# Kernel tuning notes

Hardware: AMD Instinct MI355X
Metric: run time of the kernel (lower is better)

## Reference

```python
"""Hybrid chunk-causal streaming-encoder trunk (YOCO-style dual path).

Layers 0..N_A_LAYERS-1: pre-RMSNorm S5 diagonal state-space mixer (64 groups of 16
channels, each driving a 64-dim complex-diagonal MIMO state, ZOH discretised,
associative scan over positions, Re(C s) + D u, GELU, GLU), then a SwiGLU FFN.
After the last S5 layer (including its FFN) one shared K/V is computed: RMSNorm,
then a single projection to [K1 | K2 | V] with partial rotary on K1/K2.
Layers N_A_LAYERS..DEPTH-1: pre-RMSNorm differential attention (own queries Q1/Q2,
learned lambda, per-head RMSNorm, (1 - lambda_init) scale, output projection)
reading the shared K/V under the block-causal chunk mask, then a SwiGLU FFN.
Final RMSNorm.

Input  x: (BATCH, SEQ, D_MODEL) float32.  Output: (BATCH, SEQ, D_MODEL).
"""
import math
import jax, jax.numpy as jnp
from jax import lax

D_MODEL = 1024
BATCH = 1
SEQ = 16384
DEPTH = 2

CHUNK = 64
N_A_LAYERS = DEPTH // 2
N_B_LAYERS = DEPTH - N_A_LAYERS
SSM_GROUP = 16
N_GROUPS = D_MODEL // SSM_GROUP
SSM_STATE = 64
DT_MIN = 1e-3
DT_MAX = 1e-1
N_HEADS = 8
HEAD_DIM = 64
V_DIM = 2 * HEAD_DIM
ROT_DIM = HEAD_DIM // 4
ROPE_THETA = 500000.0
Q_BLOCK = 128
LAMBDA_INIT_STD = 0.1
FFN_HIDDEN = ((8 * D_MODEL + 3 * 256 - 1) // (3 * 256)) * 256
EPS = 1e-6


def rmsnorm(x, g):
    xf = x.astype(jnp.float32)
    xf = xf * lax.rsqrt(jnp.mean(xf * xf, axis=-1, keepdims=True) + EPS)
    return (xf * g.astype(jnp.float32)).astype(x.dtype)


def apply_partial_rope(x, pos):
    half = ROT_DIM // 2
    inv_freq = ROPE_THETA ** (-jnp.arange(half, dtype=jnp.float32) * 2.0 / ROT_DIM)
    ang = pos.astype(jnp.float32)[:, None] * inv_freq[None, :]
    cos = jnp.cos(ang)[None, :, None, :]
    sin = jnp.sin(ang)[None, :, None, :]
    xf = x.astype(jnp.float32)
    x1 = xf[..., :half]
    x2 = xf[..., half:ROT_DIM]
    rest = xf[..., ROT_DIM:]
    return jnp.concatenate([x1 * cos - x2 * sin, x2 * cos + x1 * sin, rest], axis=-1)


def swiglu(hn, w1, w3, w2):
    return (jax.nn.silu(hn @ w1) * (hn @ w3)) @ w2


def _cdiag_combine(e1, e2):
    a1r, a1i, b1r, b1i = e1
    a2r, a2i, b2r, b2i = e2
    return (a2r * a1r - a2i * a1i,
            a2r * a1i + a2i * a1r,
            a2r * b1r - a2i * b1i + b2r,
            a2r * b1i + a2i * b1r + b2i)


def s5_mixer(u, lam_re, lam_im, log_dt, b_re, b_im, c_re, c_im, d_skip, w_glu):
    f32 = jnp.float32
    bsz, L, _ = u.shape
    uf = u.astype(f32)
    lr, li = lam_re.astype(f32), lam_im.astype(f32)
    dt = jnp.exp(log_dt.astype(f32))[:, None]
    mag = jnp.exp(lr * dt)
    abar_re, abar_im = mag * jnp.cos(li * dt), mag * jnp.sin(li * dt)
    nr, ni = abar_re - 1.0, abar_im
    den = lr * lr + li * li
    fr = (nr * lr + ni * li) / den
    fi = (ni * lr - nr * li) / den
    br, bi = b_re.astype(f32), b_im.astype(f32)
    bb_re = fr[..., None] * br - fi[..., None] * bi
    bb_im = fr[..., None] * bi + fi[..., None] * br
    ug = uf.reshape(bsz, L, N_GROUPS, SSM_GROUP)
    bu_re = jnp.einsum('blgc,gpc->blgp', ug, bb_re)
    bu_im = jnp.einsum('blgc,gpc->blgp', ug, bb_im)
    a_re = jnp.broadcast_to(abar_re, bu_re.shape)
    a_im = jnp.broadcast_to(abar_im, bu_im.shape)
    _, _, s_re, s_im = lax.associative_scan(_cdiag_combine, (a_re, a_im, bu_re, bu_im), axis=1)
    y = (jnp.einsum('blgp,gcp->blgc', s_re, c_re.astype(f32))
         - jnp.einsum('blgp,gcp->blgc', s_im, c_im.astype(f32)))
    y = y.reshape(bsz, L, D_MODEL) + d_skip.astype(f32) * uf
    z = jax.nn.gelu(y)
    za, zb = jnp.split(z @ w_glu.astype(f32), 2, axis=-1)
    return (za * jax.nn.sigmoid(zb)).astype(u.dtype)


def shared_kv(h, kv_norm_g, w_kv, pos):
    bsz, L, _ = h.shape
    kv = rmsnorm(h, kv_norm_g) @ w_kv
    hk = N_HEADS * HEAD_DIM
    k1 = kv[..., :hk].reshape(bsz, L, N_HEADS, HEAD_DIM)
    k2 = kv[..., hk:2 * hk].reshape(bsz, L, N_HEADS, HEAD_DIM)
    v = kv[..., 2 * hk:].reshape(bsz, L, N_HEADS, V_DIM).astype(jnp.float32)
    return apply_partial_rope(k1, pos), apply_partial_rope(k2, pos), v


def diff_attention(hn, k1, k2, v, w_q, lq1, lk1, lq2, lk2, subln_g, w_o, lam_init, pos):
    f32 = jnp.float32
    bsz, L, _ = hn.shape
    hq = N_HEADS * HEAD_DIM
    q = hn @ w_q
    q1 = apply_partial_rope(q[..., :hq].reshape(bsz, L, N_HEADS, HEAD_DIM), pos)
    q2 = apply_partial_rope(q[..., hq:].reshape(bsz, L, N_HEADS, HEAD_DIM), pos)
    lam = (jnp.exp(jnp.sum(lq1.astype(f32) * lk1.astype(f32)))
           - jnp.exp(jnp.sum(lq2.astype(f32) * lk2.astype(f32))) + lam_init)
    nblk = L // Q_BLOCK
    q1b = q1.reshape(bsz, nblk, Q_BLOCK, N_HEADS, HEAD_DIM).transpose(1, 0, 2, 3, 4)
    q2b = q2.reshape(bsz, nblk, Q_BLOCK, N_HEADS, HEAD_DIM).transpose(1, 0, 2, 3, 4)
    qpos = pos.reshape(nblk, Q_BLOCK)
    k_chunk = pos // CHUNK
    scale = HEAD_DIM ** -0.5

    def block(args):
        q1c, q2c, qp = args
        mask = (k_chunk[None, :] <= (qp // CHUNK)[:, None])[None, None]
        s1 = jnp.einsum('bqhd,bkhd->bhqk', q1c, k1) * scale
        s2 = jnp.einsum('bqhd,bkhd->bhqk', q2c, k2) * scale
        p1 = jax.nn.softmax(jnp.where(mask, s1, -jnp.inf), axis=-1)
        p2 = jax.nn.softmax(jnp.where(mask, s2, -jnp.inf), axis=-1)
        return jnp.einsum('bhqk,bkhe->bqhe', p1 - lam * p2, v)

    o = lax.map(block, (q1b, q2b, qpos))
    o = o.transpose(1, 0, 2, 3, 4).reshape(bsz, L, N_HEADS, V_DIM)
    o = rmsnorm(o, subln_g) * (1.0 - lam_init)
    return o.reshape(bsz, L, N_HEADS * V_DIM).astype(hn.dtype) @ w_o


def setup_inputs(seed: int = 0) -> dict:
    key = jax.random.key(seed)
    ks = jax.random.split(key, 32)
    f32 = jnp.float32
    D, F, G, P, C = D_MODEL, FFN_HIDDEN, N_GROUPS, SSM_STATE, SSM_GROUP
    nrm = lambda k, shape, s: jax.random.normal(k, shape, f32) * s
    x = jax.random.normal(ks[0], (BATCH, SEQ, D), f32)
    norm_mix_g = 1.0 + nrm(ks[1], (DEPTH, D), 0.02)
    norm_ffn_g = 1.0 + nrm(ks[2], (DEPTH, D), 0.02)
    ffn_w1 = nrm(ks[3], (DEPTH, D, F), D ** -0.5)
    ffn_w3 = nrm(ks[4], (DEPTH, D, F), D ** -0.5)
    ffn_w2 = nrm(ks[5], (DEPTH, F, D), F ** -0.5)
    ssm_lam_re = -0.5 + nrm(ks[6], (N_A_LAYERS, G, P), 0.01)
    ssm_lam_im = math.pi * jnp.arange(P, dtype=f32)[None, None, :] + nrm(ks[7], (N_A_LAYERS, G, P), 0.01)
    ssm_log_dt = jax.random.uniform(ks[8], (N_A_LAYERS, G), f32, math.log(DT_MIN), math.log(DT_MAX))
    ssm_b_re = nrm(ks[9], (N_A_LAYERS, G, P, C), (0.5 / C) ** 0.5)
    ssm_b_im = nrm(ks[10], (N_A_LAYERS, G, P, C), (0.5 / C) ** 0.5)
    ssm_c_re = nrm(ks[11], (N_A_LAYERS, G, C, P), (0.5 / P) ** 0.5)
    ssm_c_im = nrm(ks[12], (N_A_LAYERS, G, C, P), (0.5 / P) ** 0.5)
    ssm_d = nrm(ks[13], (N_A_LAYERS, D), 1.0)
    ssm_w_glu = nrm(ks[14], (N_A_LAYERS, D, 2 * D), D ** -0.5)
    kv_norm_g = 1.0 + nrm(ks[15], (D,), 0.02)
    w_kv = nrm(ks[16], (D, 2 * N_HEADS * HEAD_DIM + N_HEADS * V_DIM), D ** -0.5)
    attn_w_q = nrm(ks[17], (N_B_LAYERS, D, 2 * N_HEADS * HEAD_DIM), D ** -0.5)
    attn_lq1 = nrm(ks[18], (N_B_LAYERS, HEAD_DIM), LAMBDA_INIT_STD)
    attn_lk1 = nrm(ks[19], (N_B_LAYERS, HEAD_DIM), LAMBDA_INIT_STD)
    attn_lq2 = nrm(ks[20], (N_B_LAYERS, HEAD_DIM), LAMBDA_INIT_STD)
    attn_lk2 = nrm(ks[21], (N_B_LAYERS, HEAD_DIM), LAMBDA_INIT_STD)
    attn_subln_g = 1.0 + nrm(ks[22], (N_B_LAYERS, V_DIM), 0.02)
    attn_w_o = nrm(ks[23], (N_B_LAYERS, N_HEADS * V_DIM, D), (N_HEADS * V_DIM) ** -0.5)
    final_norm_g = 1.0 + nrm(ks[24], (D,), 0.02)
    return {"x": x, "norm_mix_g": norm_mix_g, "norm_ffn_g": norm_ffn_g,
            "ffn_w1": ffn_w1, "ffn_w3": ffn_w3, "ffn_w2": ffn_w2,
            "ssm_lam_re": ssm_lam_re, "ssm_lam_im": ssm_lam_im, "ssm_log_dt": ssm_log_dt,
            "ssm_b_re": ssm_b_re, "ssm_b_im": ssm_b_im, "ssm_c_re": ssm_c_re, "ssm_c_im": ssm_c_im,
            "ssm_d": ssm_d, "ssm_w_glu": ssm_w_glu, "kv_norm_g": kv_norm_g, "w_kv": w_kv,
            "attn_w_q": attn_w_q, "attn_lq1": attn_lq1, "attn_lk1": attn_lk1,
            "attn_lq2": attn_lq2, "attn_lk2": attn_lk2, "attn_subln_g": attn_subln_g,
            "attn_w_o": attn_w_o, "final_norm_g": final_norm_g}


def reference(x, norm_mix_g, norm_ffn_g, ffn_w1, ffn_w3, ffn_w2,
              ssm_lam_re, ssm_lam_im, ssm_log_dt, ssm_b_re, ssm_b_im, ssm_c_re, ssm_c_im,
              ssm_d, ssm_w_glu, kv_norm_g, w_kv,
              attn_w_q, attn_lq1, attn_lk1, attn_lq2, attn_lk2, attn_subln_g, attn_w_o,
              final_norm_g):
    L = x.shape[1]
    pos = jnp.arange(L, dtype=jnp.int32)
    h = x
    k1 = k2 = v = None
    for l in range(DEPTH):
        hn = rmsnorm(h, norm_mix_g[l])
        if l < N_A_LAYERS:
            h = h + s5_mixer(hn, ssm_lam_re[l], ssm_lam_im[l], ssm_log_dt[l],
                             ssm_b_re[l], ssm_b_im[l], ssm_c_re[l], ssm_c_im[l],
                             ssm_d[l], ssm_w_glu[l])
        else:
            if l == N_A_LAYERS:
                k1, k2, v = shared_kv(h, kv_norm_g, w_kv, pos)
            j = l - N_A_LAYERS
            lam_init = 0.8 - 0.6 * math.exp(-0.3 * l)
            h = h + diff_attention(hn, k1, k2, v, attn_w_q[j], attn_lq1[j], attn_lk1[j],
                                   attn_lq2[j], attn_lk2[j], attn_subln_g[j], attn_w_o[j],
                                   lam_init, pos)
        h = h + swiglu(rmsnorm(h, norm_ffn_g[l]), ffn_w1[l], ffn_w3[l], ffn_w2[l])
    return rmsnorm(h, final_norm_g)
```

## Files before the change

kernel.hip:

```cpp
#include <hip/hip_runtime.h>
#include <hip/hip_cooperative_groups.h>
#include <stdint.h>
#include <string.h>
#include <stdio.h>
namespace cg = cooperative_groups;

typedef unsigned short bf16_t;
typedef short bf16x8 __attribute__((ext_vector_type(8)));
typedef float f32x16 __attribute__((ext_vector_type(16)));
typedef float f32x4 __attribute__((ext_vector_type(4)));
typedef float f32x2 __attribute__((ext_vector_type(2)));
typedef unsigned u32x4 __attribute__((ext_vector_type(4)));
typedef unsigned u32x2 __attribute__((ext_vector_type(2)));

#define L_SEQ 16384
#define DM 1024
#define FFN 2816
#define NTHREADS 512
#ifndef REP_ATTN
#define REP_ATTN 1
#endif
#ifndef REP_UP
#define REP_UP 1
#endif
#define REP_GLU 1
#define REP_KVQ 1
#define REP_S5 1
#define REP_SLOC 1
#define REP_PREP 1
#define LDS_BYTES 139264
#define EPSV 1e-6f
#define LAM_INIT 0.35550906759096927f
#define QSCALE 0.18033688011112042f

static constexpr size_t MiB = 1024ull * 1024ull;
static constexpr size_t OFF_WGLU = 0;
static constexpr size_t OFF_WUP0 = 4 * MiB;
static constexpr size_t OFF_WDN0 = 15 * MiB;
static constexpr size_t OFF_WKVQ = 20 * MiB + MiB / 2;
static constexpr size_t OFF_WO = 26 * MiB + MiB / 2;
static constexpr size_t OFF_WUP1 = 28 * MiB + MiB / 2;
static constexpr size_t OFF_WDN1 = 39 * MiB + MiB / 2;
static constexpr size_t OFF_SSQ = 45 * MiB;
static constexpr size_t OFF_A64 = 49 * MiB;
static constexpr size_t OFF_BAR = 49 * MiB + MiB / 2;
static constexpr size_t OFF_A = 50 * MiB;
static constexpr size_t OFF_HN0 = OFF_A;
static constexpr size_t OFF_Z = OFF_A + 32 * MiB;
static constexpr size_t OFF_ACT = OFF_A;
static constexpr size_t OFF_K1 = OFF_A;
static constexpr size_t OFF_K2 = OFF_A + 16 * MiB;
static constexpr size_t OFF_VT = OFF_A + 32 * MiB;
static constexpr size_t OFF_Q1 = OFF_A + 64 * MiB;
static constexpr size_t OFF_Q2 = OFF_A + 80 * MiB;
static constexpr size_t OFF_B = 146 * MiB;
static constexpr size_t OFF_KT = OFF_B;
static constexpr size_t OFF_W1 = OFF_B + 4 * MiB;
static constexpr size_t OFF_W3 = OFF_B + 20 * MiB;
static constexpr size_t OFF_SLOC = OFF_B + 36 * MiB;
static constexpr size_t OFF_SPREV = OFF_B + 44 * MiB;
static constexpr size_t OFF_HB = OFF_B;
static constexpr size_t OFF_ON = OFF_B + 32 * MiB;

struct WJob { const float* src; bf16_t* dst; const float* gain; int K; int N; int ldsrc; int col0; int mode; int rowoff; float scale; int tile0; int ntn; int pad; };

struct Params {
    const float *x, *norm_mix_g, *norm_ffn_g, *ffn_w1, *ffn_w3, *ffn_w2;
    const float *lam_re, *lam_im, *log_dt, *b_re, *b_im, *c_re, *c_im, *ssm_d, *w_glu;
    const float *kv_norm_g, *w_kv, *w_q, *lq1, *lk1, *lq2, *lk2, *subln_g, *w_o, *final_g;
    float* out;
    char* ws;
    WJob jobs[12];
    int njobs; int ntiles_w;
};

__device__ __forceinline__ int get_tid(int wave_s) { int t = wave_s * 64 + (int)__builtin_amdgcn_mbcnt_hi(~0u, __builtin_amdgcn_mbcnt_lo(~0u, 0u)); asm volatile("" : "+v"(t)); return t; }
__device__ __forceinline__ unsigned pk_bf16(float lo, float hi) { unsigned r; asm("v_cvt_pk_bf16_f32 %0, %1, %2" : "=v"(r) : "v"(lo), "v"(hi)); return r; }
__device__ __forceinline__ float bf_lo(unsigned u) { return __uint_as_float(u << 16); }
__device__ __forceinline__ float bf_hi(unsigned u) { return __uint_as_float(u & 0xffff0000u); }
__device__ __forceinline__ float fast_rcp(float x) { return __builtin_amdgcn_rcpf(x); }
__device__ __forceinline__ float fast_exp2(float x) { return __builtin_amdgcn_exp2f(x); }
__device__ __forceinline__ float sigmoidf_(float x) { return fast_rcp(1.0f + fast_exp2(-1.4426950408889634f * x)); }
__device__ __forceinline__ float gelu_tanh(float x) {
    const float u = 0.7978845608028654f * x * (1.0f + 0.044715f * x * x);
    return x * fast_rcp(1.0f + fast_exp2(-2.8853900817779268f * u));
}

struct Seg { const bf16_t* W; long wrs; long wkhi; const bf16_t* X; long xrs; long xkhi; };

struct TileCtx { int wn, wm, lane; };

template <class Epi>
__device__ __forceinline__ void gemm_tile(const int wave_s, char* lds, const Seg s0, const int nk0_, const Seg s1, const int nk1_, Epi& epi) {
    int tid = get_tid(wave_s);
    const int lane = tid & 63;
    const int wn = wave_s >> 2, wm = wave_s & 3;
    const int lr = lane & 31, h = lane >> 5;
    const int nk0 = nk0_ * 2, nk1 = nk1_ * 2, nk = nk0 + nk1;
    const int cch = (lane & 3) ^ ((lane >> 4) & 3);
    const int row0 = wave_s * 32 + (lane >> 2);
    f32x16 acc[4][2];
#pragma unroll
    for (int a = 0; a < 4; ++a)
#pragma unroll
        for (int b = 0; b < 2; ++b)
#pragma unroll
            for (int r = 0; r < 16; ++r) acc[a][b][r] = 0.f;
    auto issue = [&](int t) {
        const bool first = t < nk0;
        const bf16_t* W = first ? s0.W : s1.W; const bf16_t* X = first ? s0.X : s1.X;
        const long wrs = first ? s0.wrs : s1.wrs, xrs = first ? s0.xrs : s1.xrs;
        const long wkhi = first ? s0.wkhi : s1.wkhi, xkhi = first ? s0.xkhi : s1.xkhi;
        const int kt = first ? t : t - nk0;
        const long kc = kt * 2 + (cch >> 1);
        const bf16_t* wp = W + (long)row0 * wrs + kc * wkhi + (cch & 1) * 8;
        const bf16_t* xp = X + (long)row0 * xrs + kc * xkhi + (cch & 1) * 8;
        char* st = lds + (t & 3) * 32768 + wave_s * 2048;
        __builtin_amdgcn_global_load_lds((const unsigned*)wp, (__attribute__((address_space(3))) unsigned*)(st), 16, 0, 0);
        __builtin_amdgcn_global_load_lds((const unsigned*)(wp + 16 * wrs), (__attribute__((address_space(3))) unsigned*)(st + 1024), 16, 0, 0);
        __builtin_amdgcn_global_load_lds((const unsigned*)xp, (__attribute__((address_space(3))) unsigned*)(st + 16384), 16, 0, 0);
        __builtin_amdgcn_global_load_lds((const unsigned*)(xp + 16 * xrs), (__attribute__((address_space(3))) unsigned*)(st + 16384 + 1024), 16, 0, 0);
    };
    const int sw = (lr >> 2) & 3;
    const int aoff = (wn * 128 + lr) * 64, boff = 16384 + (wm * 64 + lr) * 64;
    const int ch0 = ((0 + h) ^ sw) << 4, ch1 = ((2 + h) ^ sw) << 4;
    bf16x8 a0[4], b0[2], a1[4], b1[2];
    epi.pre(wm, lane, wn);
    issue(0); issue(1); issue(2); issue(3);
    asm volatile("s_waitcnt vmcnt(12)" ::: "memory");
    __builtin_amdgcn_s_barrier(); asm volatile("" ::: "memory");
#pragma unroll
    for (int nb = 0; nb < 4; ++nb) a0[nb] = *(const bf16x8*)(lds + aoff + nb * 2048 + ch0);
#pragma unroll
    for (int mb = 0; mb < 2; ++mb) b0[mb] = *(const bf16x8*)(lds + boff + mb * 2048 + ch0);
    for (int t = 0; t < nk; ++t) {
        const char* st = lds + (t & 3) * 32768;
#pragma unroll
        for (int nb = 0; nb < 4; ++nb) a1[nb] = *(const bf16x8*)(st + aoff + nb * 2048 + ch1);
#pragma unroll
        for (int mb = 0; mb < 2; ++mb) b1[mb] = *(const bf16x8*)(st + boff + mb * 2048 + ch1);
#pragma unroll
        for (int nb = 0; nb < 4; ++nb)
#pragma unroll
            for (int mb = 0; mb < 2; ++mb) acc[nb][mb] = __builtin_amdgcn_mfma_f32_32x32x16_bf16(a0[nb], b0[mb], acc[nb][mb], 0, 0, 0);
        const int rem = nk - 1 - t;
        if (rem >= 3) asm volatile("s_waitcnt vmcnt(8)" ::: "memory");
        else if (rem == 2) asm volatile("s_waitcnt vmcnt(4)" ::: "memory");
        else asm volatile("s_waitcnt vmcnt(0)" ::: "memory");
        asm volatile("s_waitcnt lgkmcnt(0)" ::: "memory");
        __builtin_amdgcn_s_barrier(); asm volatile("" ::: "memory");
        if (t + 4 < nk) issue(t + 4);
        if (t + 1 < nk) {
            const char* sn = lds + ((t + 1) & 3) * 32768;
#pragma unroll
            for (int nb = 0; nb < 4; ++nb) a0[nb] = *(const bf16x8*)(sn + aoff + nb * 2048 + ch0);
#pragma unroll
            for (int mb = 0; mb < 2; ++mb) b0[mb] = *(const bf16x8*)(sn + boff + mb * 2048 + ch0);
        }
#pragma unroll
        for (int nb = 0; nb < 4; ++nb)
#pragma unroll
            for (int mb = 0; mb < 2; ++mb) acc[nb][mb] = __builtin_amdgcn_mfma_f32_32x32x16_bf16(a1[nb], b1[mb], acc[nb][mb], 0, 0, 0);
    }
    TileCtx c; c.wn = wn; c.wm = wm; c.lane = lane;
    epi(acc, c);
}

template <int NPART>
__device__ __forceinline__ float rstd_from(const float* ssq, int token) {
    float v[NPART];
#pragma unroll
    for (int i = 0; i < NPART; ++i) v[i] = ssq[(size_t)i * L_SEQ + token];
    float s = 0.f;
#pragma unroll
    for (int i = 0; i < NPART; ++i) s += v[i];
    return rsqrtf(s * (1.0f / DM) + EPSV);
}

struct EpiSloc {
    float* dst;
    __device__ __forceinline__ void pre(int, int, int) {}
    __device__ __forceinline__ void operator()(f32x16 (&acc)[4][2], const TileCtx& c) const {
        if (c.wn != 0) return;
// ... 254 lines not shown
#pragma unroll
        for (int i = 0; i < 4; ++i) { v[i] = *(const f32x4*)(p.x + (size_t)row * DM + lane * 4 + 256 * i); s += v[i][0] * v[i][0] + v[i][1] * v[i][1] + v[i][2] * v[i][2] + v[i][3] * v[i][3]; }
#pragma unroll
        for (int o = 32; o >= 1; o >>= 1) s += __shfl_xor(s, o);
        const float rs = rsqrtf(s * (1.0f / DM) + EPSV);
#pragma unroll
        for (int i = 0; i < 4; ++i) { const f32x4 g = *(const f32x4*)(p.norm_mix_g + lane * 4 + 256 * i);
            u32x2 o; o[0] = pk_bf16(v[i][0] * rs * g[0], v[i][1] * rs * g[1]); o[1] = pk_bf16(v[i][2] * rs * g[2], v[i][3] * rs * g[3]);
            { const int col = lane * 4 + 256 * i; *(u32x2*)(hn0 + (size_t)(col >> 4) * 262144 + (size_t)(row >> 6) * 1024 + (row & 63) * 16 + (col & 15)) = o; } }
    }
}

__device__ __forceinline__ void attn_item(const int wave_s, const Params& p, int head, int qb, float lam, char* lds) {
    int tid = get_tid(wave_s); asm volatile("" : "+v"(tid));
    const int lane = tid & 63, wid = tid >> 6;
    const int mp = wid >> 2, g = wid & 3;
    const int lr = lane & 31, h = lane >> 5, sw = (lane >> 1) & 7;
    const bf16_t* K1 = (const bf16_t*)(p.ws + OFF_K1) + (size_t)head * L_SEQ * 64;
    const bf16_t* K2 = (const bf16_t*)(p.ws + OFF_K2) + (size_t)head * L_SEQ * 64;
    const bf16_t* VT = (const bf16_t*)(p.ws + OFF_VT) + (size_t)head * 128 * L_SEQ;
    const bf16_t* Q = (const bf16_t*)(p.ws + (mp ? OFF_Q2 : OFF_Q1)) + (size_t)head * L_SEQ * 64;
    const int q0 = qb * 128 + g * 32;
    bf16x8 qf[4];
#pragma unroll
    for (int s = 0; s < 4; ++s) qf[s] = *(const bf16x8*)(Q + (size_t)(q0 + lr) * 64 + 16 * s + 8 * h);
    const int nkt = 2 * qb + 2;
    const int my_last = 2 * qb + (g >> 1);
    f32x16 O[4];
#pragma unroll
    for (int e = 0; e < 4; ++e)
#pragma unroll
        for (int r = 0; r < 16; ++r) O[e][r] = 0.f;
    float m_run = -1e30f, l_run = 0.f;
    const int lrow = lane >> 3;
    const int ck = (lane & 7) ^ (((wave_s & 1) * 4 + (lane >> 4)) & 7);
    const int cv0 = (lane & 7) ^ (lane >> 4), cv1 = (lane & 7) ^ (4 + (lane >> 4));
    const bf16_t* k1p = K1 + (size_t)(wave_s * 8 + lrow) * 64 + ck * 8;
    const bf16_t* k2p = K2 + (size_t)(wave_s * 8 + lrow) * 64 + ck * 8;
    const bf16_t* v0p = VT + (size_t)(wave_s * 16 + lrow) * L_SEQ + cv0 * 8;
    const bf16_t* v1p = VT + (size_t)(wave_s * 16 + 8 + lrow) * L_SEQ + cv1 * 8;
    auto issue = [&](int kt) {
        char* st = lds + (kt & 3) * 32768;
        __builtin_amdgcn_global_load_lds((const unsigned*)(k1p + (size_t)kt * 4096), (__attribute__((address_space(3))) unsigned*)(st + wave_s * 1024), 16, 0, 0);
        __builtin_amdgcn_global_load_lds((const unsigned*)(k2p + (size_t)kt * 4096), (__attribute__((address_space(3))) unsigned*)(st + 8192 + wave_s * 1024), 16, 0, 0);
        __builtin_amdgcn_global_load_lds((const unsigned*)(v0p + kt * 64), (__attribute__((address_space(3))) unsigned*)(st + 16384 + wave_s * 2048), 16, 0, 0);
        __builtin_amdgcn_global_load_lds((const unsigned*)(v1p + kt * 64), (__attribute__((address_space(3))) unsigned*)(st + 16384 + wave_s * 2048 + 1024), 16, 0, 0);
    };
    issue(0); issue(1);
    if (nkt > 2) issue(2);
    if (nkt > 2) asm volatile("s_waitcnt vmcnt(8)" ::: "memory");
    else asm volatile("s_waitcnt vmcnt(4)" ::: "memory");
    __builtin_amdgcn_s_barrier(); asm volatile("" ::: "memory");
    const int koff_ = mp * 8192 + lr * 128, voff_ = 16384 + lr * 128;
    int chk[4], chv[4];
#pragma unroll
    for (int s = 0; s < 4; ++s) { chk[s] = ((2 * s + h) ^ sw) << 4; chv[s] = chk[s]; }
    bf16x8 kf[8], vf[8];
#pragma unroll
    for (int i = 0; i < 8; ++i) kf[i] = *(const bf16x8*)(lds + koff_ + (i >> 2) * 4096 + chk[i & 3]);
    for (int kt = 0; kt < nkt; ++kt) {
        const bool active = kt <= my_last;
        const char* stg = lds + (kt & 3) * 32768;
        f32x16 S[2];
        bf16x8 pf[2][2];
        if (active) {
#pragma unroll
            for (int kb = 0; kb < 2; ++kb) {
#pragma unroll
                for (int r = 0; r < 16; ++r) S[kb][r] = 0.f;
#pragma unroll
                for (int s = 0; s < 4; ++s) S[kb] = __builtin_amdgcn_mfma_f32_32x32x16_bf16(kf[kb * 4 + s], qf[s], S[kb], 0, 0, 0);
            }
#pragma unroll
            for (int i = 0; i < 8; ++i) vf[i] = *(const bf16x8*)(stg + voff_ + (i & 3) * 4096 + chv[i >> 2]);
            __builtin_amdgcn_sched_barrier(0);
            float mt = S[0][0];
#pragma unroll
            for (int r = 1; r < 16; ++r) mt = fmaxf(mt, S[0][r]);
#pragma unroll
            for (int r = 0; r < 16; ++r) mt = fmaxf(mt, S[1][r]);
            mt = fmaxf(mt, __shfl_xor(mt, 32));
            const bool need = mt > m_run + 8.0f;
            if (__any(need)) {
                const float mnew = need ? mt : m_run;
                const float alpha = fast_exp2(m_run - mnew);
                m_run = mnew; l_run *= alpha;
#pragma unroll
                for (int e = 0; e < 4; ++e)
#pragma unroll
                    for (int r = 0; r < 16; ++r) O[e][r] *= alpha;
            }
            float ls = 0.f;
#pragma unroll
            for (int kb = 0; kb < 2; ++kb)
#pragma unroll
                for (int s = 0; s < 2; ++s) { float e_[8];
#pragma unroll
                    for (int j = 0; j < 8; ++j) { e_[j] = fast_exp2(S[kb][8 * s + j] - m_run); ls += e_[j]; }
                    u32x4 pk; pk[0] = pk_bf16(e_[0], e_[1]); pk[1] = pk_bf16(e_[2], e_[3]); pk[2] = pk_bf16(e_[4], e_[5]); pk[3] = pk_bf16(e_[6], e_[7]);
                    pf[kb][s] = __builtin_bit_cast(bf16x8, pk); }
            l_run += ls;
        }
        const int rem = nkt - 1 - kt;
        if (rem >= 2) asm volatile("s_waitcnt vmcnt(4)" ::: "memory");
        else asm volatile("s_waitcnt vmcnt(0)" ::: "memory");
        __builtin_amdgcn_s_barrier(); asm volatile("" ::: "memory");
        if (kt + 3 < nkt) issue(kt + 3);
        if (kt + 1 <= my_last) {
            const char* sn = lds + ((kt + 1) & 3) * 32768;
#pragma unroll
            for (int i = 0; i < 8; ++i) kf[i] = *(const bf16x8*)(sn + koff_ + (i >> 2) * 4096 + chk[i & 3]);
        }
        __builtin_amdgcn_sched_barrier(0);
        if (active) {
#pragma unroll
            for (int i = 0; i < 8; ++i) O[i & 3] = __builtin_amdgcn_mfma_f32_32x32x16_bf16(vf[i], pf[0][i >> 2], O[i & 3], 0, 0, 0);
#pragma unroll
            for (int i = 0; i < 8; ++i) vf[i] = *(const bf16x8*)(stg + voff_ + (i & 3) * 4096 + (((4 + 2 * (i >> 2) + h) ^ sw) << 4));
#pragma unroll
            for (int i = 0; i < 8; ++i) O[i & 3] = __builtin_amdgcn_mfma_f32_32x32x16_bf16(vf[i], pf[1][i >> 2], O[i & 3], 0, 0, 0);
        }
    }
    __syncthreads();
    const float lt = l_run + __shfl_xor(l_run, 32);
    const float inv = fast_rcp(lt) * (mp ? lam : 1.0f);
    float* ex = (float*)lds;
    if (mp == 1) {
#pragma unroll
        for (int e = 0; e < 4; ++e)
#pragma unroll
            for (int r = 0; r < 16; ++r) ex[((g * 4 + e) * 16 + r) * 64 + lane] = O[e][r] * inv;
    }
    __syncthreads();
    if (mp == 0) {
        float ss = 0.f;
#pragma unroll
        for (int e = 0; e < 4; ++e)
#pragma unroll
            for (int r = 0; r < 16; ++r) { const float o = O[e][r] * inv - ex[((g * 4 + e) * 16 + r) * 64 + lane]; O[e][r] = o; ss += o * o; }
        ss += __shfl_xor(ss, 32);
        const float rs = rsqrtf(ss * (1.0f / 128.0f) + EPSV) * (1.0f - LAM_INIT);
        bf16_t* on = (bf16_t*)(p.ws + OFF_ON) + (size_t)(q0 + lr) * DM + head * 128;
#pragma unroll
        for (int e = 0; e < 4; ++e)
#pragma unroll
            for (int rq = 0; rq < 4; ++rq) { const int ee = e * 32 + rq * 8 + 4 * h; const f32x4 gg = *(const f32x4*)(p.subln_g + ee);
                u32x2 b; b[0] = pk_bf16(O[e][4 * rq] * rs * gg[0], O[e][4 * rq + 1] * rs * gg[1]); b[1] = pk_bf16(O[e][4 * rq + 2] * rs * gg[2], O[e][4 * rq + 3] * rs * gg[3]);
                *(u32x2*)(on + ee) = b; }
    }
    __syncthreads();
}


__device__ __forceinline__ void gbar(const int wave_s, unsigned* ctr, unsigned target) {
    __syncthreads();
    if (get_tid(wave_s) == 0) {
        __builtin_amdgcn_fence(__ATOMIC_RELEASE, "agent");
        asm volatile("s_waitcnt vmcnt(0)" ::: "memory");
        __hip_atomic_fetch_add(ctr, 1u, __ATOMIC_RELAXED, __HIP_MEMORY_SCOPE_AGENT);
        while (__hip_atomic_load(ctr, __ATOMIC_RELAXED, __HIP_MEMORY_SCOPE_AGENT) < target) __builtin_amdgcn_s_sleep(2);
        __builtin_amdgcn_fence(__ATOMIC_ACQUIRE, "agent");
        asm volatile("s_waitcnt vmcnt(0)" ::: "memory");
    }
    __syncthreads();
}


__device__ __forceinline__ bool tile_map(int r, int bid, int nb, int NT, int& nt, int& mt) {
    if (nb == 256) {
        const int x = bid & 7, li = bid >> 3, q = li + 32 * r;
        if (q >= 8 * NT) return false;
        const int mi = q & 3, rest = q >> 2, mg = rest / NT;
        nt = rest - mg * NT; mt = x * 8 + mg * 4 + mi; return true;
    }
    const int t = bid + r * nb; if (t >= NT * 64) return false;
    nt = t % NT; mt = t / NT; return true;
}

__global__ void __launch_bounds__(NTHREADS) mega(const Params p) {
    __shared__ __attribute__((aligned(16))) char lds[LDS_BYTES];
    cg::grid_group grid = cg::this_grid();
    const int wave_s = __builtin_amdgcn_readfirstlane((int)(threadIdx.x >> 6));
    const int nb = gridDim.x, bid = blockIdx.x;
    char* ws = p.ws;
    bf16_t* hn0 = (bf16_t*)(ws + OFF_HN0);
    bf16_t* hb = (bf16_t*)(ws + OFF_HB);
    float* ssq0 = (float*)(ws + OFF_SSQ);
    float* ssq1 = ssq0 + 16 * L_SEQ; float* ssq2 = ssq1 + 16 * L_SEQ; float* ssq3 = ssq2 + 16 * L_SEQ;
    const Seg nul = {nullptr, 0, 0, nullptr, 0, 0};
    unsigned* bar = (unsigned*)(ws + OFF_BAR); unsigned nbar = 0;

    { const int nwork = p.ntiles_w + 256;
      for (int rep = 0; rep < REP_PREP; ++rep) {
          if (nb >= 128) {
              if (bid < 64) s5_tables(wave_s, p, bid, lds);
              else for (int it = bid - 64; it < nwork; it += nb - 64) { if (it < p.ntiles_w) wtile(wave_s, p, it, lds); else rms0_item(wave_s, p, it - p.ntiles_w); }
          } else {
              for (int it = bid; it < 64 + nwork; it += nb) { if (it < 64) s5_tables(wave_s, p, it, lds); else if (it < 64 + p.ntiles_w) wtile(wave_s, p, it - 64, lds); else rms0_item(wave_s, p, it - 64 - p.ntiles_w); }
          }
      } }
    grid.sync();
    for (int rep = 0; rep < REP_SLOC; ++rep)
    for (int g = bid; g < 64; g += nb) {
        Seg s = {(const bf16_t*)(ws + OFF_W1) + (size_t)g * 128 * 1024, 1024, 16, hn0 + (size_t)g * 262144, 1024, 16};
        EpiSloc e = {(float*)lds};
        gemm_tile(wave_s, lds, s, 16, nul, 0, e);
        __syncthreads();
        {
            const int lane_ = get_tid(wave_s) & 63, w_ = wave_s;
            const f32x2 a = ((const f32x2*)(ws + OFF_A64))[g * 64 + lane_];
            const float* sl = (const float*)lds + (w_ * 32) * 132;
            float sr = 0.f, si = 0.f;
#pragma unroll
            for (int j = 0; j < 32; ++j) { const float xr = sl[j * 132 + lane_], xi = sl[j * 132 + 64 + lane_]; const float nr = a[0] * sr - a[1] * si + xr, ni = a[0] * si + a[1] * sr + xi; sr = nr; si = ni; }
            f32x2* carry = (f32x2*)(lds + 135168);
            { f32x2 c; c[0] = sr; c[1] = si; carry[w_ * 64 + lane_] = c; }
            float pr = a[0], pi = a[1];
#pragma unroll
            for (int q = 0; q < 5; ++q) { const float nr = pr * pr - pi * pi, ni = 2.f * pr * pi; pr = nr; pi = ni; }
            __syncthreads();
            sr = 0.f; si = 0.f;
            for (int v = 0; v < w_; ++v) { const f32x2 c = carry[v * 64 + lane_]; const float nr = pr * sr - pi * si + c[0], ni = pr * si + pi * sr + c[1]; sr = nr; si = ni; }
            bf16_t* sp = (bf16_t*)(ws + OFF_SPREV) + (size_t)g * 256 * 128 + (size_t)(w_ * 32) * 128;
#pragma unroll
            for (int j = 0; j < 32; ++j) {
                sp[j * 128 + lane_] = (bf16_t)(pk_bf16(sr, 0.f) & 0xffffu); sp[j * 128 + 64 + lane_] = (bf16_t)(pk_bf16(si, 0.f) & 0xffffu);
                const float xr = sl[j * 132 + lane_], xi = sl[j * 132 + 64 + lane_];
                const float nr = a[0] * sr - a[1] * si + xr, ni = a[0] * si + a[1] * sr + xi; sr = nr; si = ni;
            }
        }
        __syncthreads();
    }
    gbar(wave_s, bar, (unsigned)nb * (++nbar));
    for (int rep = 0; rep < REP_S5; ++rep)
    for (int t0 = bid; t0 < 256; t0 += nb) {
        const int t = (nb == 256) ? ((t0 & 7) * 32 + (t0 >> 3)) : t0;
        const int g = t >> 2, i = 3 - (t & 3);
        const bf16_t* sprev = (const bf16_t*)(ws + OFF_SPREV) + (size_t)g * 256 * 128;
        Seg s0 = {(const bf16_t*)(ws + OFF_KT) + (size_t)g * 127 * 256 + 63 * 256 + (size_t)(i * 256) * 16, 16, -256, hn0 + (size_t)g * 262144, 1024, 16};
        Seg s1 = {(const bf16_t*)(ws + OFF_W3) + (size_t)g * 1024 * 128 + (size_t)(i * 256) * 128, 128, 16, sprev, 128, 16};
        EpiS5 e = {hn0, p.ssm_d, (bf16_t*)(ws + OFF_Z), g, i * 256};
        gemm_tile(wave_s, lds, s0, 4 * (i + 1), s1, 2, e);
    }
    gbar(wave_s, bar, (unsigned)nb * (++nbar));
    for (int rep = 0; rep < REP_GLU; ++rep)
    for (int r = 0, nt, mt; tile_map(r, bid, nb, 8, nt, mt); ++r) {
        Seg s = {(const bf16_t*)(ws + OFF_WGLU) + (size_t)nt * 256 * DM, DM, 16, (const bf16_t*)(ws + OFF_Z) + (size_t)mt * 256 * 16, 16, 262144};
        EpiGlu e = {p.x, p.out, hb, ssq0, nt * 256, mt * 256};
        gemm_tile(wave_s, lds, s, 16, nul, 0, e);
    }
    gbar(wave_s, bar, (unsigned)nb * (++nbar));
#pragma unroll
    for (int layer = 0; layer < 2; ++layer) {
        if (layer == 1) {
            for (int rep = 0; rep < REP_KVQ; ++rep)
            for (int r = 0, nt, mt; tile_map(r, bid, nb, 12, nt, mt); ++r) {
                Seg s = {(const bf16_t*)(ws + OFF_WKVQ) + (size_t)nt * 256 * DM, DM, 16, hb + (size_t)mt * 256 * DM, DM, 16};
                EpiKvq e = {ssq1, ws, nt * 256, mt * 256, {0.f, 0.f}};
                gemm_tile(wave_s, lds, s, 16, nul, 0, e);
            }
            gbar(wave_s, bar, (unsigned)nb * (++nbar));
            {
                float a1 = 0.f, a2 = 0.f;
                for (int i = 0; i < 64; ++i) { a1 += p.lq1[i] * p.lk1[i]; a2 += p.lq2[i] * p.lk2[i]; }
                const float lam = expf(a1) - expf(a2) + LAM_INIT;
                for (int rep = 0; rep < REP_ATTN; ++rep)
                for (int it = bid; it < 1024; it += nb) {
                    const int head = it & 7, r = it >> 3, rnd = r >> 5, j = r & 31;
                    const int qb = (rnd == 0) ? 127 - j : (rnd == 1) ? 64 + j : (rnd == 2) ? 63 - j : j;
                    attn_item(wave_s, p, head, qb, lam, lds);
                }
            }
            gbar(wave_s, bar, (unsigned)nb * (++nbar));
            for (int r = 0, nt, mt; tile_map(r, bid, nb, 4, nt, mt); ++r) {
                Seg s = {(const bf16_t*)(ws + OFF_WO) + (size_t)nt * 256 * DM, DM, 16, (const bf16_t*)(ws + OFF_ON) + (size_t)mt * 256 * DM, DM, 16};
                EpiRes e = {p.out, hb, ssq2, nt * 256, mt * 256};
                gemm_tile(wave_s, lds, s, 16, nul, 0, e);
            }
            gbar(wave_s, bar, (unsigned)nb * (++nbar));
        }
        {
            const bf16_t* wup = (const bf16_t*)(ws + (layer ? OFF_WUP1 : OFF_WUP0));
            for (int rep = 0; rep < REP_UP; ++rep)
            for (int r = 0, nt, mt; tile_map(r, bid, nb, 22, nt, mt); ++r) {
                Seg s = {wup + (size_t)nt * 256 * DM, DM, 16, hb + (size_t)mt * 256 * DM, DM, 16};
                if (layer == 0) { EpiUp<16> e = {ssq0, (bf16_t*)(ws + OFF_ACT), nt * 256, mt * 256, {0.f, 0.f}}; gemm_tile(wave_s, lds, s, 16, nul, 0, e); }
                else { EpiUp<8> e = {ssq2, (bf16_t*)(ws + OFF_ACT), nt * 256, mt * 256, {0.f, 0.f}}; gemm_tile(wave_s, lds, s, 16, nul, 0, e); }
            }
        }
        gbar(wave_s, bar, (unsigned)nb * (++nbar));
        {
            const bf16_t* wdn = (const bf16_t*)(ws + (layer ? OFF_WDN1 : OFF_WDN0));
            for (int r = 0, nt, mt; tile_map(r, bid, nb, 4, nt, mt); ++r) {
                Seg s = {wdn + (size_t)nt * 256 * FFN, FFN, 16, (const bf16_t*)(ws + OFF_ACT) + (size_t)mt * 256 * FFN, FFN, 16};
                EpiRes e = {p.out, layer ? (bf16_t*)nullptr : hb, layer ? ssq3 : ssq1, nt * 256, mt * 256};
                gemm_tile(wave_s, lds, s, FFN / 64, nul, 0, e);
            }
        }
        gbar(wave_s, bar, (unsigned)nb * (++nbar));
    }
    {
        const int lane = get_tid(wave_s) & 63, wid = wave_s;
        for (int row = bid * 8 + wid; row < L_SEQ; row += nb * 8) {
            float s = 0.f;
            for (int i = 0; i < 8; ++i) s += ssq3[(size_t)i * L_SEQ + row];
            const float rs = rsqrtf(s * (1.0f / DM) + EPSV);
#pragma unroll
            for (int i = 0; i < 4; ++i) { const size_t off = (size_t)row * DM + lane * 4 + 256 * i;
                f32x4 v = *(const f32x4*)(p.out + off); const f32x4 g = *(const f32x4*)(p.final_g + lane * 4 + 256 * i);
                v[0] *= rs * g[0]; v[1] *= rs * g[1]; v[2] *= rs * g[2]; v[3] *= rs * g[3]; *(f32x4*)(p.out + off) = v; }
        }
    }
}

static void add_job(Params& P, int& nt, const float* src, bf16_t* dst, const float* gain, int K, int N, int ld, int col0, int mode, int rowoff, float scale) {
    WJob& J = P.jobs[P.njobs++];
    J.src = src; J.dst = dst; J.gain = gain; J.K = K; J.N = N; J.ldsrc = ld; J.col0 = col0; J.mode = mode; J.rowoff = rowoff; J.scale = scale; J.tile0 = nt; J.ntn = N / 256; J.pad = 0;
    nt += (K / 64) * (N / 256);
}

extern "C" void kernel_launch(void* const* d_in, const int* in_sizes, int n_in, void* d_out, int out_size, void* d_ws, size_t ws_size, hipStream_t stream) {
    Params P; memset(&P, 0, sizeof(P));
    P.x = (const float*)d_in[0]; P.norm_mix_g = (const float*)d_in[1]; P.norm_ffn_g = (const float*)d_in[2];
    P.ffn_w1 = (const float*)d_in[3]; P.ffn_w3 = (const float*)d_in[4]; P.ffn_w2 = (const float*)d_in[5];
    P.lam_re = (const float*)d_in[6]; P.lam_im = (const float*)d_in[7]; P.log_dt = (const float*)d_in[8];
    P.b_re = (const float*)d_in[9]; P.b_im = (const float*)d_in[10]; P.c_re = (const float*)d_in[11]; P.c_im = (const float*)d_in[12];
    P.ssm_d = (const float*)d_in[13]; P.w_glu = (const float*)d_in[14]; P.kv_norm_g = (const float*)d_in[15]; P.w_kv = (const float*)d_in[16];
    P.w_q = (const float*)d_in[17]; P.lq1 = (const float*)d_in[18]; P.lk1 = (const float*)d_in[19]; P.lq2 = (const float*)d_in[20]; P.lk2 = (const float*)d_in[21];
    P.subln_g = (const float*)d_in[22]; P.w_o = (const float*)d_in[23]; P.final_g = (const float*)d_in[24];
    P.out = (float*)d_out; P.ws = (char*)d_ws;
    char* ws = (char*)d_ws; int nt = 0;
    const size_t FW = (size_t)DM * FFN;
    add_job(P, nt, P.w_glu, (bf16_t*)(ws + OFF_WGLU), nullptr, DM, 1024, 2048, 0, 1, 0, 1.0f);
    add_job(P, nt, P.w_glu, (bf16_t*)(ws + OFF_WGLU), nullptr, DM, 1024, 2048, 1024, 2, 0, 1.0f);
    add_job(P, nt, P.ffn_w1, (bf16_t*)(ws + OFF_WUP0), P.norm_ffn_g, DM, FFN, FFN, 0, 1, 0, 1.0f);
    add_job(P, nt, P.ffn_w3, (bf16_t*)(ws + OFF_WUP0), P.norm_ffn_g, DM, FFN, FFN, 0, 2, 0, 1.0f);
    add_job(P, nt, P.ffn_w2, (bf16_t*)(ws + OFF_WDN0), nullptr, FFN, DM, DM, 0, 0, 0, 1.0f);
    add_job(P, nt, P.w_kv, (bf16_t*)(ws + OFF_WKVQ), P.kv_norm_g, DM, 2048, 2048, 0, 0, 0, 1.0f);
    add_job(P, nt, P.w_q, (bf16_t*)(ws + OFF_WKVQ), P.norm_mix_g + DM, DM, 1024, 1024, 0, 0, 2048, QSCALE);
    add_job(P, nt, P.w_o, (bf16_t*)(ws + OFF_WO), nullptr, DM, DM, DM, 0, 0, 0, 1.0f);
    add_job(P, nt, P.ffn_w1 + FW, (bf16_t*)(ws + OFF_WUP1), P.norm_ffn_g + DM, DM, FFN, FFN, 0, 1, 0, 1.0f);
    add_job(P, nt, P.ffn_w3 + FW, (bf16_t*)(ws + OFF_WUP1), P.norm_ffn_g + DM, DM, FFN, FFN, 0, 2, 0, 1.0f);
    add_job(P, nt, P.ffn_w2 + FW, (bf16_t*)(ws + OFF_WDN1), nullptr, FFN, DM, DM, 0, 0, 0, 1.0f);
    P.ntiles_w = nt;
    static int grid_blocks = 0;
    if (!grid_blocks) {
        int dev = 0, cus = 0, per_cu = 0;
        hipGetDevice(&dev);
        hipDeviceGetAttribute(&cus, hipDeviceAttributeMultiprocessorCount, dev);
        hipOccupancyMaxActiveBlocksPerMultiprocessor(&per_cu, mega, NTHREADS, 0);
        if (per_cu < 1) per_cu = 1;
        grid_blocks = cus * 1;
    }
    hipMemsetAsync(ws + OFF_BAR, 0, 256, stream);
    void* args[] = {&P};
    hipError_t e = hipLaunchCooperativeKernel((void*)mega, dim3(grid_blocks), dim3(NTHREADS), args, 0, stream);
    if (e != hipSuccess) fprintf(stderr, "cooperative launch failed: %s (grid %d)\n", hipGetErrorString(e), grid_blocks);
}
```

Baseline: 2.386 ms.

## Replace flat grid barrier with hierarchical per-XCD barrier

```diff
diff --git a/kernel.hip b/kernel.hip
--- a/kernel.hip
+++ b/kernel.hip
@@ -28,7 +28,7 @@
 #define REP_S5 1
 #define REP_SLOC 1
 #define REP_PREP 1
-#define LDS_BYTES 139264
+#define LDS_BYTES 139280
 #define EPSV 1e-6f
 #define LAM_INIT 0.35550906759096927f
 #define QSCALE 0.18033688011112042f
@@ -589,19 +589,41 @@
 }
 
 
-__device__ __forceinline__ void gbar(const int wave_s, unsigned* ctr, unsigned target) {
+#define XB_XCNT(j)  (64 + 64 * (j))
+#define XB_XSUB(j)  (1088 + 64 * (j))
+#define XB_XGEN(j)  (2112 + 64 * (j))
+#define XB_TOP      3136
+#define XB_TOPGEN   3200
+#define XB_WORDS    3264
+__device__ __forceinline__ unsigned xb_ld(unsigned* p) { return __hip_atomic_load(p, __ATOMIC_RELAXED, __HIP_MEMORY_SCOPE_AGENT); }
+__device__ __forceinline__ unsigned xb_add(unsigned* p, unsigned v) { return __hip_atomic_fetch_add(p, v, __ATOMIC_RELAXED, __HIP_MEMORY_SCOPE_AGENT); }
+__device__ __forceinline__ unsigned xb_xcc_id() { return (unsigned)__builtin_amdgcn_s_getreg((3 << 11) | 20) & 0xFu; }
+__device__ __forceinline__ void gbar(const int wave_s, unsigned* bar, volatile unsigned* st) {
+    asm volatile("s_waitcnt vmcnt(0)" ::: "memory");
     __syncthreads();
     if (get_tid(wave_s) == 0) {
-        __builtin_amdgcn_fence(__ATOMIC_RELEASE, "agent");
-        asm volatile("s_waitcnt vmcnt(0)" ::: "memory");
-        __hip_atomic_fetch_add(ctr, 1u, __ATOMIC_RELAXED, __HIP_MEMORY_SCOPE_AGENT);
-        while (__hip_atomic_load(ctr, __ATOMIC_RELAXED, __HIP_MEMORY_SCOPE_AGENT) < target) __builtin_amdgcn_s_sleep(2);
-        __builtin_amdgcn_fence(__ATOMIC_ACQUIRE, "agent");
-        asm volatile("s_waitcnt vmcnt(0)" ::: "memory");
-    }
-    __syncthreads();
-}
-
+        __builtin_amdgcn_s_waitcnt(0);
+        const unsigned x = st[2], nloc = st[0], nx = st[1];
+        const unsigned old = xb_add(&bar[XB_XSUB(x)], 1u);
+        const unsigned gen = old / nloc;
+        if (old + 1u == (gen + 1u) * nloc) {
+            __builtin_amdgcn_fence(__ATOMIC_RELEASE, "agent");
+            asm volatile("s_waitcnt vmcnt(0)" ::: "memory");
+            const unsigned og = xb_add(&bar[XB_TOP], 1u);
+            const unsigned tg = og / nx;
+            if (og + 1u == (tg + 1u) * nx) xb_add(&bar[XB_TOPGEN], 1u);
+            else while (xb_ld(&bar[XB_TOPGEN]) == tg) __builtin_amdgcn_s_sleep(1);
+            __builtin_amdgcn_fence(__ATOMIC_ACQUIRE, "agent");
+            xb_add(&bar[XB_XGEN(x)], 1u);
+            asm volatile("s_waitcnt vmcnt(0)" ::: "memory");
+        } else {
+            while (xb_ld(&bar[XB_XGEN(x)]) == gen) __builtin_amdgcn_s_sleep(1);
+            __builtin_amdgcn_fence(__ATOMIC_ACQUIRE, "agent");
+            asm volatile("s_waitcnt vmcnt(0)" ::: "memory");
+        }
+    }
+    __syncthreads();
+}
 
 __device__ __forceinline__ bool tile_map(int r, int bid, int nb, int NT, int& nt, int& mt) {
     if (nb == 256) {
@@ -625,7 +647,9 @@
     float* ssq0 = (float*)(ws + OFF_SSQ);
     float* ssq1 = ssq0 + 16 * L_SEQ; float* ssq2 = ssq1 + 16 * L_SEQ; float* ssq3 = ssq2 + 16 * L_SEQ;
     const Seg nul = {nullptr, 0, 0, nullptr, 0, 0};
-    unsigned* bar = (unsigned*)(ws + OFF_BAR); unsigned nbar = 0;
+    unsigned* bar = (unsigned*)(ws + OFF_BAR);
+    volatile unsigned* xst = (volatile unsigned*)(lds + LDS_BYTES - 16);
+    if (get_tid(wave_s) == 0) xb_add(&bar[XB_XCNT(xb_xcc_id())], 1u);
 
     { const int nwork = p.ntiles_w + 256;
       for (int rep = 0; rep < REP_PREP; ++rep) {
@@ -637,6 +661,12 @@
           }
       } }
     grid.sync();
+    if (get_tid(wave_s) == 0) {
+        const unsigned x = xb_xcc_id(); unsigned cnt = 0u, mine = 1u;
+        for (unsigned j = 0; j < 16; ++j) { const unsigned c = xb_ld(&bar[XB_XCNT(j)]); cnt += (c > 0u) ? 1u : 0u; if (j == x) mine = c; }
+        xst[0] = mine ? mine : 1u; xst[1] = cnt ? cnt : 1u; xst[2] = x;
+    }
+    __syncthreads();
     for (int rep = 0; rep < REP_SLOC; ++rep)
     for (int g = bid; g < 64; g += nb) {
         Seg s = {(const bf16_t*)(ws + OFF_W1) + (size_t)g * 128 * 1024, 1024, 16, hn0 + (size_t)g * 262144, 1024, 16};
@@ -668,7 +698,7 @@
         }
         __syncthreads();
     }
-    gbar(wave_s, bar, (unsigned)nb * (++nbar));
+    gbar(wave_s, bar, xst);
     for (int rep = 0; rep < REP_S5; ++rep)
     for (int t0 = bid; t0 < 256; t0 += nb) {
         const int t = (nb == 256) ? ((t0 & 7) * 32 + (t0 >> 3)) : t0;
@@ -679,14 +709,14 @@
         EpiS5 e = {hn0, p.ssm_d, (bf16_t*)(ws + OFF_Z), g, i * 256};
         gemm_tile(wave_s, lds, s0, 4 * (i + 1), s1, 2, e);
     }
-    gbar(wave_s, bar, (unsigned)nb * (++nbar));
+    gbar(wave_s, bar, xst);
     for (int rep = 0; rep < REP_GLU; ++rep)
     for (int r = 0, nt, mt; tile_map(r, bid, nb, 8, nt, mt); ++r) {
         Seg s = {(const bf16_t*)(ws + OFF_WGLU) + (size_t)nt * 256 * DM, DM, 16, (const bf16_t*)(ws + OFF_Z) + (size_t)mt * 256 * 16, 16, 262144};
         EpiGlu e = {p.x, p.out, hb, ssq0, nt * 256, mt * 256};
         gemm_tile(wave_s, lds, s, 16, nul, 0, e);
     }
-    gbar(wave_s, bar, (unsigned)nb * (++nbar));
+    gbar(wave_s, bar, xst);
 #pragma unroll
     for (int layer = 0; layer < 2; ++layer) {
         if (layer == 1) {
@@ -696,7 +726,7 @@
                 EpiKvq e = {ssq1, ws, nt * 256, mt * 256, {0.f, 0.f}};
                 gemm_tile(wave_s, lds, s, 16, nul, 0, e);
             }
-            gbar(wave_s, bar, (unsigned)nb * (++nbar));
+            gbar(wave_s, bar, xst);
             {
                 float a1 = 0.f, a2 = 0.f;
                 for (int i = 0; i < 64; ++i) { a1 += p.lq1[i] * p.lk1[i]; a2 += p.lq2[i] * p.lk2[i]; }
@@ -708,13 +738,13 @@
                     attn_item(wave_s, p, head, qb, lam, lds);
                 }
             }
-            gbar(wave_s, bar, (unsigned)nb * (++nbar));
+            gbar(wave_s, bar, xst);
             for (int r = 0, nt, mt; tile_map(r, bid, nb, 4, nt, mt); ++r) {
                 Seg s = {(const bf16_t*)(ws + OFF_WO) + (size_t)nt * 256 * DM, DM, 16, (const bf16_t*)(ws + OFF_ON) + (size_t)mt * 256 * DM, DM, 16};
                 EpiRes e = {p.out, hb, ssq2, nt * 256, mt * 256};
                 gemm_tile(wave_s, lds, s, 16, nul, 0, e);
             }
-            gbar(wave_s, bar, (unsigned)nb * (++nbar));
+            gbar(wave_s, bar, xst);
         }
         {
             const bf16_t* wup = (const bf16_t*)(ws + (layer ? OFF_WUP1 : OFF_WUP0));
@@ -725,7 +755,7 @@
                 else { EpiUp<8> e = {ssq2, (bf16_t*)(ws + OFF_ACT), nt * 256, mt * 256, {0.f, 0.f}}; gemm_tile(wave_s, lds, s, 16, nul, 0, e); }
             }
         }
-        gbar(wave_s, bar, (unsigned)nb * (++nbar));
+        gbar(wave_s, bar, xst);
         {
             const bf16_t* wdn = (const bf16_t*)(ws + (layer ? OFF_WDN1 : OFF_WDN0));
             for (int r = 0, nt, mt; tile_map(r, bid, nb, 4, nt, mt); ++r) {
@@ -734,7 +764,7 @@
                 gemm_tile(wave_s, lds, s, FFN / 64, nul, 0, e);
             }
         }
-        gbar(wave_s, bar, (unsigned)nb * (++nbar));
+        gbar(wave_s, bar, xst);
     }
     {
         const int lane = get_tid(wave_s) & 63, wid = wave_s;
@@ -789,7 +819,7 @@
         if (per_cu < 1) per_cu = 1;
         grid_blocks = cus * 1;
     }
-    hipMemsetAsync(ws + OFF_BAR, 0, 256, stream);
+    hipMemsetAsync(ws + OFF_BAR, 0, 16384, stream);
     void* args[] = {&P};
     hipError_t e = hipLaunchCooperativeKernel((void*)mega, dim3(grid_blocks), dim3(NTHREADS), args, 0, stream);
     if (e != hipSuccess) fprintf(stderr, "cooperative launch failed: %s (grid %d)\n", hipGetErrorString(e), grid_blocks);
```

Result: faster. 2.195 ms (-8.0%).
